# Kernel optimization log

Hardware: AMD Instinct MI355X
Metric: run time of the kernel (lower is better)

Reference implementation:

```python
import math
import jax
import jax.numpy as jnp
from jax import lax

D_MODEL = 2048
BATCH = 2
SEQ = 8192
DEPTH = 4

GRID_W = 64
CTX_LEN = 256
A_HEADS = 8
A_HEAD_DIM = 128
A_WIDTH = A_HEADS * A_HEAD_DIM
B_HEADS = 8
B_HEAD_DIM = 128
B_WIDTH = B_HEADS * B_HEAD_DIM
SHORT_CONV = 4
CHUNK = 64
RNN_WIDTH = D_MODEL
RNN_BLOCKS = 8
RNN_BLOCK = RNN_WIDTH // RNN_BLOCKS
RNN_CONV = 4
RG_C = 8.0
FFN_HIDDEN = ((8 * D_MODEL + 3 * 256 - 1) // (3 * 256)) * 256
N_EVEN = (DEPTH + 1) // 2
N_ODD = DEPTH // 2
DN_ALPHA = (2 * DEPTH) ** 0.25
DN_BETA = (8 * DEPTH) ** -0.25
EPS = 1e-6
EVEN_SPLIT_SIZES = (A_WIDTH, A_WIDTH, A_WIDTH, A_WIDTH, A_WIDTH, B_WIDTH, B_WIDTH, B_WIDTH, B_WIDTH, 2 * B_HEADS, 2 * B_HEADS)
EVEN_IN = 5 * A_WIDTH + 4 * B_WIDTH + 4 * B_HEADS


def _layer_norm(x, g, b):
    xf = x.astype(jnp.float32)
    mu = jnp.mean(xf, axis=-1, keepdims=True)
    var = jnp.mean(jnp.square(xf - mu), axis=-1, keepdims=True)
    return ((xf - mu) * lax.rsqrt(var + EPS) * g + b).astype(x.dtype)


def _rms_heads(o, w):
    of = o.astype(jnp.float32)
    of = of * lax.rsqrt(jnp.mean(jnp.square(of), axis=-1, keepdims=True) + EPS)
    return (of.reshape(o.shape[:2] + (-1,)) * w).astype(o.dtype)


def _l2norm(t):
    tf = t.astype(jnp.float32)
    return (tf * lax.rsqrt(jnp.sum(jnp.square(tf), axis=-1, keepdims=True) + EPS)).astype(t.dtype)


def _dwconv(x, w):
    k_w = w.shape[0]
    t_len = x.shape[1]
    left = k_w // 2
    xp = jnp.pad(x, ((0, 0), (left, k_w - 1 - left), (0, 0)))
    out = xp[:, 0:t_len] * w[0]
    for k in range(1, k_w):
        out = out + xp[:, k:k + t_len] * w[k]
    return out


def _split_cols(p, sizes):
    out, start = [], 0
    for s in sizes:
        out.append(p[..., start:start + s])
        start += s
    return out


def _to_chunks(t):
    bsz, t_len = t.shape[:2]
    t = t.reshape((bsz, t_len // CHUNK, CHUNK) + t.shape[2:])
    return jnp.swapaxes(jnp.moveaxis(t, 1, 0), 2, 3)


def _from_chunks(o):
    o = jnp.moveaxis(jnp.swapaxes(o, 2, 3), 0, 1)
    return o.reshape((o.shape[0], -1) + o.shape[3:])


def _hgrn2_scan(q, k, log_f, v, s0):
    dt = v.dtype
    q, k, log_f, v = (_to_chunks(t.astype(jnp.float32)) for t in (q, k, log_f, v))
    g_cum = jnp.cumsum(log_f, axis=-2)
    causal = jnp.tril(jnp.ones((CHUNK, CHUNK), dtype=bool))

    def step(s, inp):
        qc, kc, gc, vc = inp
        diff = gc[..., :, None, :] - gc[..., None, :, :]
        decay = jnp.exp(jnp.where(causal[:, :, None], diff, -jnp.inf))
        scores = jnp.einsum('bhtc,bhsc,bhtsc->bhts', qc, kc, decay)
        o = jnp.einsum('bhtc,bhcv->bhtv', qc * jnp.exp(gc), s) + jnp.einsum('bhts,bhsv->bhtv', scores, vc)
        g_last = gc[..., -1:, :]
        s = jnp.exp(g_last[..., 0, :])[..., None] * s + jnp.einsum('bhsc,bhsv->bhcv', kc * jnp.exp(g_last - gc), vc)
        return s, o

    s_final, o = lax.scan(step, s0, (q, k, g_cum, v))
    return _from_chunks(o).astype(dt), s_final


def _gdn_scan(q, k, v, g, beta, s0):
    dt = v.dtype
    dv = v.shape[-1]
    q, k, v, g, beta = (_to_chunks(t.astype(jnp.float32)) for t in (q, k, v, g, beta))
    g_cum = jnp.cumsum(g, axis=-1)
    causal = jnp.tril(jnp.ones((CHUNK, CHUNK), dtype=bool))
    strict = jnp.tril(jnp.ones((CHUNK, CHUNK), dtype=bool), -1)
    decay = jnp.exp(jnp.where(causal, g_cum[..., :, None] - g_cum[..., None, :], -jnp.inf))
    kb = k * beta[..., None]
    a_mat = jnp.where(strict, jnp.einsum('nbhtd,nbhsd->nbhts', kb, k) * decay, 0.0)
    rhs = jnp.concatenate([v * beta[..., None], kb * jnp.exp(g_cum)[..., None]], axis=-1)
    sol = lax.linalg.triangular_solve(jnp.eye(CHUNK, dtype=jnp.float32) + a_mat, rhs, left_side=True, lower=True)
    u, w = sol[..., :dv], sol[..., dv:]
    attn = jnp.einsum('nbhtd,nbhsd->nbhts', q, k) * decay

    def step(s, inp):
        qc, kc, gc, uc, wc, ac = inp
        v_new = uc - jnp.einsum('bhtc,bhcv->bhtv', wc, s)
        o = jnp.einsum('bhtc,bhcv->bhtv', qc * jnp.exp(gc)[..., None], s) + jnp.einsum('bhts,bhsv->bhtv', ac, v_new)
        g_last = gc[..., -1:]
        s = jnp.exp(g_last)[..., None] * s + jnp.einsum('bhsc,bhsv->bhcv', kc * jnp.exp(g_last - gc)[..., None], v_new)
        return s, o

    s_final, o = lax.scan(step, s0, (q, k, g_cum, u, w, attn))
    return _from_chunks(o).astype(dt), s_final


def _linear_scan(log_a, b, h0):
    dt = b.dtype
    a = jnp.exp(log_a.astype(jnp.float32))
    b = b.astype(jnp.float32)
    b = b.at[:, 0].add(a[:, 0] * h0)

    def combine(left, right):
        return left[0] * right[0], right[0] * left[1] + right[1]

    _, h = lax.associative_scan(combine, (a, b), axis=1)
    return h.astype(dt), h[:, -1]


def _bidir(scan_fn, ctx_fwd, ctx_bwd, lat_fwd, lat_bwd, s0):
    rev = lambda args: tuple(jnp.flip(t, axis=1) for t in args)
    oc_f, sc_f = scan_fn(*ctx_fwd, s0)
    ol_f, _ = scan_fn(*lat_fwd, sc_f)
    oc_b, sc_b = scan_fn(*rev(ctx_bwd), s0)
    ol_b, _ = scan_fn(*rev(lat_bwd), sc_b)
    return oc_f + jnp.flip(oc_b, axis=1), ol_f + jnp.flip(ol_b, axis=1)


def _even_prep(h, w_in, conv_w, a_log, dt_bias, lb):
    bsz, t_len = h.shape[:2]
    heads = lambda t, n: t.reshape(bsz, t_len, n, -1)
    aq, ai, af_fwd, af_bwd, ag, bq, bk, bv, bz, ba, bb = _split_cols(h @ w_in, EVEN_SPLIT_SIZES)
    a_q = heads(jax.nn.silu(aq), A_HEADS) * A_HEAD_DIM ** -0.5
    a_v = heads(ai, A_HEADS)
    hgrn = []
    for f_pre in (af_fwd, af_bwd):
        log_f = heads(jnp.log(lb + (1.0 - lb) * jax.nn.sigmoid(f_pre)), A_HEADS)
        hgrn.append((a_q, -jnp.expm1(log_f), log_f, a_v))
    qkv = jax.nn.silu(_dwconv(jnp.concatenate([bq, bk, bv], axis=-1), conv_w))
    bq, bk, bv = jnp.split(qkv, 3, axis=-1)
    b_q = _l2norm(heads(bq, B_HEADS)) * B_HEAD_DIM ** -0.5
    b_k = _l2norm(heads(bk, B_HEADS))
    b_v = heads(bv, B_HEADS)
    g = -jnp.exp(a_log) * jax.nn.softplus(ba.reshape(bsz, t_len, 2, B_HEADS) + dt_bias)
    beta = jax.nn.sigmoid(bb.reshape(bsz, t_len, 2, B_HEADS))
    gdn = [(b_q, b_k, b_v, g[:, :, d], beta[:, :, d]) for d in range(2)]
    return hgrn, gdn, ag, bz


def _even_mixer(hx, hc, w_in, conv_w, a_log, dt_bias, lb, norm_a, norm_b, w_out, need_ctx):
    bsz = hx.shape[0]
    hgrn_x, gdn_x, ag_x, bz_x = _even_prep(hx, w_in, conv_w, a_log, dt_bias, lb)
    hgrn_c, gdn_c, ag_c, bz_c = _even_prep(hc, w_in, conv_w, a_log, dt_bias, lb)
    s0_a = jnp.zeros((bsz, A_HEADS, A_HEAD_DIM, A_HEAD_DIM), jnp.float32)
    s0_b = jnp.zeros((bsz, B_HEADS, B_HEAD_DIM, B_HEAD_DIM), jnp.float32)
    oa_c, oa_x = _bidir(_hgrn2_scan, hgrn_c[0], hgrn_c[1], hgrn_x[0], hgrn_x[1], s0_a)
    ob_c, ob_x = _bidir(_gdn_scan, gdn_c[0], gdn_c[1], gdn_x[0], gdn_x[1], s0_b)

    def merge(oa, ob, ag, bz):
        ya = _rms_heads(oa, norm_a) * jax.nn.silu(ag)
        yb = _rms_heads(ob, norm_b) * jax.nn.silu(bz)
        return jnp.concatenate([ya, yb], axis=-1) @ w_out

    yx = merge(oa_x, ob_x, ag_x, bz_x)
    yc = merge(oa_c, ob_c, ag_c, bz_c) if need_ctx else None
    return yx, yc


def _odd_prep(h, w_in, conv_w, conv_b, gate_w, gate_b, lam):
    bsz, t_len = h.shape[:2]
    y_br, x_br = jnp.split(h @ w_in, 2, axis=-1)
    xc = _dwconv(x_br, conv_w) + conv_b
    gates = jnp.einsum('btnk,dgnkj->dgbtnj', xc.reshape(bsz, t_len, RNN_BLOCKS, RNN_BLOCK), gate_w)
    gates = gates.reshape(2, 2, bsz, t_len, RNN_WIDTH) + gate_b[:, :, None, None, :]
    r = jax.nn.sigmoid(gates[:, 0])
    i = jax.nn.sigmoid(gates[:, 1])
    log_a = -RG_C * r * jax.nn.softplus(-lam)[:, None, None, :]
    b = jnp.sqrt(-jnp.expm1(2.0 * log_a)) * (i * xc)
    return jax.nn.gelu(y_br), [(log_a[d], b[d]) for d in range(2)]


def _odd_mixer(hx, hc, w_in, conv_w, conv_b, gate_w, gate_b, lam, w_out, need_ctx):
    bsz, n_tok = hx.shape[:2]
    rows = n_tok // GRID_W
    hx_col = hx.reshape(bsz, rows, GRID_W, -1).transpose(0, 2, 1, 3).reshape(bsz, n_tok, -1)
    gx, dx = _odd_prep(hx_col, w_in, conv_w, conv_b, gate_w, gate_b, lam)
    gc, dc = _odd_prep(hc, w_in, conv_w, conv_b, gate_w, gate_b, lam)
    h0 = jnp.zeros((bsz, RNN_WIDTH), jnp.float32)
    rc, rx = _bidir(_linear_scan, dc[0], dc[1], dx[0], dx[1], h0)
    yx = ((gx * rx) @ w_out).reshape(bsz, GRID_W, rows, -1).transpose(0, 2, 1, 3).reshape(bsz, n_tok, -1)
    yc = (gc * rc) @ w_out if need_ctx else None
    return yx, yc


def _ffn(h, w_gu, w_down):
    gte, up = jnp.split(h @ w_gu, 2, axis=-1)
    return (jax.nn.silu(gte) * up) @ w_down


def _modulation(cond, w, b):
    return jnp.split(jax.nn.silu(cond) @ w + b, 6, axis=-1)


def setup_inputs(seed: int = 0) -> dict:
    key = jax.random.key(seed)
    ks = jax.random.split(key, 32)
    f32 = jnp.float32
    nrm = lambda i, shape, s: jax.random.normal(ks[i], shape, f32) * s
    a_log = jnp.log(jax.random.uniform(ks[20], (N_EVEN, 2, B_HEADS), f32, 1.0, 16.0))
    dt = jnp.exp(jax.random.uniform(ks[21], (N_EVEN, 2, B_HEADS), f32, math.log(1e-3), math.log(1e-1)))
    dt_bias = dt + jnp.log(-jnp.expm1(-dt))
    a_pow = jax.random.uniform(ks[22], (N_ODD, 2, RNN_WIDTH), f32, 0.9, 0.999) ** (1.0 / RG_C)
    lam = jnp.log(a_pow) - jnp.log1p(-a_pow)
# ... rest of the reference not shown
```

## Files before the change

kernel.hip:

```cpp
#include <hip/hip_runtime.h>
#include <cstdio>
#include <cstdint>
#ifndef MK_ONE_LAUNCH
#define MK_ONE_LAUNCH 1
#endif
namespace pg8 {
#define PG8_LAS __attribute__((address_space(3)))
typedef unsigned short bf16_t;
typedef short bf16x8 __attribute__((ext_vector_type(8)));
typedef float f32x4 __attribute__((ext_vector_type(4)));
typedef unsigned u32x4 __attribute__((ext_vector_type(4)));
typedef unsigned u32x2 __attribute__((ext_vector_type(2)));
constexpr int BM = 256, BK = 64, HALF = 128, HTB = HALF * BK * 2  , STAGE_BYTES = 8 * HTB, NXCD = 8, WGM = 8;
__host__ __device__ __forceinline__ int lds_byte(int r, int c) { const int st = (r >> 4) * 2 + (c >> 5), rr = r & 15, cc = c & 31, ob = rr * 64 + cc * 2; return st * 1024 + (ob ^ (((ob >> 9) & 1) << 5)); }
__host__ __device__ __forceinline__ void stage_rc(int b, int& R, int& C) { const int st = b / 1024, sb = b % 1024, swz = sb ^ (((sb >> 9) & 1) << 5); R = (st >> 1) * 16 + swz / 64; C = (st & 1) * 32 + (swz % 64) / 2; }
__host__ __device__ __forceinline__ int perm32(int rho) { const int n = rho >> 4, i = rho & 15; return 8 * (i >> 2) + 4 * n + (i & 3); }

struct Unit { int pm, pn, ka; };
struct Gemm { const bf16_t* A; const bf16_t* Bt; int M, N, K, lda, ldb; };

struct StaticOrder {
    int nM, nN, nwg, G, c;
    __host__ __device__ void init(int M, int N, int G_, int c_) { nM = M / BM; nN = N / BM; nwg = nM * nN; G = G_; c = c_; }
    __host__ __device__ bool next(int i, Unit& u) const {
// ... 767 lines not shown
#pragma unroll
        for (int hh = 0; hh < 2; ++hh) { f32x4 ddv;
#pragma unroll
            for (int j = 0; j < 4; ++j) { const int idx = 4 * hh + j; const float lf = fv[hh][j], gc = row_prefix(lf), gl = __shfl(gc, (lane & 48) | 15);
                const float eg = __expf(gc), einv = __builtin_amdgcn_rcpf(eg), f = __expf(lf), dd = __expf(gl);
                const unsigned qw = qv[hh][j >> 1]; const float q = (j & 1) ? bfhi(qw) : bflo(qw);
                qt[idx] = q * eg; kh[idx] = (1.f - f) * einv; ddv[j] = dd;
                hk[((2 * s + hh) * 64 + 4 * g + j) * 4] = (bf16)f2bf(kh[idx] * dd); }
            if (i == 0) *(f32x4*)(rec + HD_OFF + (32 * s + 16 * hh + 4 * g) * 4) = ddv; }
        const bf16x8 Qf = mk8(cvtpk(qt[0], qt[1]), cvtpk(qt[2], qt[3]), cvtpk(qt[4], qt[5]), cvtpk(qt[6], qt[7]));
        const bf16x8 Kf = mk8(cvtpk(kh[0], kh[1]), cvtpk(kh[2], kh[3]), cvtpk(kh[4], kh[5]), cvtpk(kh[6], kh[7]));
        *(bf16x8*)(rec + HQ_OFF + (s * 64 + lane) * 16) = Qf;
        pacc = MFMA32(Kf, Qf, pacc);
    }
    float p[4];
#pragma unroll
    for (int r = 0; r < 4; ++r) p[r] = (4 * g + r <= i) ? pacc[r] : 0.f;
    *(bf16x4*)(rec + HP_OFF + lane * 8) = mk4(cvtpk(p[0], p[1]), cvtpk(p[2], p[3]));
}

__device__ __forceinline__ void gdn_s1(int chh, int lane, unsigned char* ws) {
    const int chain = chh / NCHUNK, ci = chh - chain * NCHUNK, b = chain >> 4, h = (chain >> 1) & 7, dir = chain & 1, i = lane & 15, g = lane >> 4;
    const int row = seq_row(b, dir, ci * 16 + i), row0 = seq_row(b, dir, ci * 16), stp = dir ? -1 : 1;
    const float* GB = (const float*)(ws + WS_GB);
    const float gval = GB[(size_t)row * 32 + dir * 8 + h], beta = GB[(size_t)row * 32 + 16 + dir * 8 + h];
    const float gc = row_prefix(gval), gl = __shfl(gc, (lane & 48) | 15), eg = __expf(gc), ekl = __expf(gl - gc);
    const bf16* qrow = (const bf16*)(ws + WS_QB) + (size_t)row * AW + h * 128 + 4 * g;
    const bf16* krow = (const bf16*)(ws + WS_KB) + (size_t)row * AW + h * 128 + 4 * g;
    unsigned char* rec = ws + WS_GREC + (size_t)chh * GREC;
    f32x4 kkacc = {0.f, 0.f, 0.f, 0.f}, qkacc = {0.f, 0.f, 0.f, 0.f};
#pragma unroll
    for (int s = 0; s < 4; ++s) {
        u32x2 qv[2], kv[2];
#pragma unroll
        for (int hh = 0; hh < 2; ++hh) { qv[hh] = *(const u32x2*)(qrow + 32 * s + 16 * hh); kv[hh] = *(const u32x2*)(krow + 32 * s + 16 * hh); }
        const bf16x8 Kf = mk8(kv[0].x, kv[0].y, kv[1].x, kv[1].y), Qf = mk8(qv[0].x, qv[0].y, qv[1].x, qv[1].y);
        kkacc = MFMA32(Kf, Kf, kkacc);
        qkacc = MFMA32(Kf, Qf, qkacc);
        unsigned qs[4];
#pragma unroll
        for (int w = 0; w < 4; ++w) { const unsigned qw = qv[w >> 1][w & 1]; qs[w] = cvtpk(bflo(qw) * eg, bfhi(qw) * eg); }
        *(bf16x8*)(rec + GQ_OFF + (s * 64 + lane) * 16) = mk8(qs[0], qs[1], qs[2], qs[3]);
    }
    float att[4], Areg[4];
#pragma unroll
    for (int r = 0; r < 4; ++r) { const float gcs = __shfl(gc, 4 * g + r), bts = __shfl(beta, 4 * g + r);
        att[r] = (4 * g + r <= i) ? qkacc[r] * __expf(gc - gcs) : 0.f;
        Areg[r] = (i < 4 * g + r) ? bts * kkacc[r] * __expf(gcs - gc) : 0.f; }
    *(bf16x4*)(rec + GAT_OFF + lane * 8) = mk4(cvtpk(att[0], att[1]), cvtpk(att[2], att[3]));
    if (lane == 0) *(float*)(rec + GAL_OFF) = __expf(gl);
    float xu[16][2], xw[16][2], kt[16][2];
    const bf16* vcol = (const bf16*)(ws + WS_VB) + h * 128 + 2 * lane; const bf16* kcol = (const bf16*)(ws + WS_KB) + h * 128 + 2 * lane;
#pragma unroll
    for (int t = 0; t < 16; ++t) { const size_t ro = (size_t)(row0 + stp * t) * AW; const unsigned vv = *(const unsigned*)(vcol + ro), kv = *(const unsigned*)(kcol + ro);
        const float bt = rdlane(beta, t), egt = rdlane(eg, t), et = rdlane(ekl, t), k0 = bflo(kv), k1 = bfhi(kv);
        xu[t][0] = bt * bflo(vv); xu[t][1] = bt * bfhi(vv); xw[t][0] = bt * egt * k0; xw[t][1] = bt * egt * k1; kt[t][0] = k0 * et; kt[t][1] = k1 * et; }
#pragma unroll
    for (int t = 1; t < 16; ++t)
#pragma unroll
        for (int s = 0; s < t; ++s) { const float a = rdlane(Areg[t & 3], s + 16 * (t >> 2));
            xu[t][0] -= a * xu[s][0]; xu[t][1] -= a * xu[s][1]; xw[t][0] -= a * xw[s][0]; xw[t][1] -= a * xw[s][1]; }
#pragma unroll
    for (int e = 0; e < 2; ++e) { const int c = 2 * lane + e, t16 = c >> 4, m = c & 15;
        const int ks = c >> 5, slot = 4 * ((c >> 4) & 1) + (c & 3), gq = (c >> 2) & 3;
#pragma unroll
        for (int gp = 0; gp < 4; ++gp) {
            *(u32x2*)(rec + GU_OFF + ((t16 * 64 + m + 16 * gp) * 4) * 2) = (u32x2){cvtpk(xu[4 * gp][e], xu[4 * gp + 1][e]), cvtpk(xu[4 * gp + 2][e], xu[4 * gp + 3][e])};
            *(u32x2*)(rec + GK_OFF + ((t16 * 64 + m + 16 * gp) * 4) * 2) = (u32x2){cvtpk(kt[4 * gp][e], kt[4 * gp + 1][e]), cvtpk(kt[4 * gp + 2][e], kt[4 * gp + 3][e])}; }
#pragma unroll
        for (int t = 0; t < 16; ++t) *(bf16*)(rec + GW_OFF + (((ks * 64 + t + 16 * gq) * 8) + slot) * 2) = (bf16)f2bf(xw[t][e]); }
}
__device__ __forceinline__ void ph_even_s1(Frame& F, const Args& a) {
    for (int chh = F.gw; chh < NCHH; chh += F.NGW) {
#ifndef EXP_B
        hgrn_s1(chh, F.lane, a.ws);
#endif
#ifndef EXP_A
        gdn_s1(chh, F.lane, a.ws);
#endif
    }
}

typedef float f32x2v __attribute__((ext_vector_type(2)));
constexpr int S2_NR = 4, S2_SLOT = 13824, S2_TB = 65536, S2_ORING = S2_NR * S2_SLOT, S2_CTL = S2_ORING + 4096, S2_SCR = S2_CTL + 256, PFD = 12;
static_assert(S2_SCR + 512 + 1024 <= S2_TB && 2 * S2_TB <= RING_BYTES, "S2 LDS map");
#define S2_SPIN(cond) do { while (cond) __builtin_amdgcn_s_sleep(1); asm volatile("" ::: "memory"); } while (0)
#define DMA16(g, l) __builtin_amdgcn_global_load_lds((const unsigned*)(g), (LAS unsigned*)(l), 16, 0, 0)
#define DMA4(g, l) __builtin_amdgcn_global_load_lds((const unsigned*)(g), (LAS unsigned*)(l), 4, 0, 0)
template <int MIXER> __device__ __forceinline__ void s2_toucher(int chain, int vs, int lane, unsigned char* ws, LAS unsigned char* tb) {
    const int b = chain >> 4, h = (chain >> 1) & 7, dir = chain & 1, stp = dir ? -1 : 1;
    constexpr int RS = MIXER == 0 ? GREC : HREC;
    const unsigned char* recs = ws + (MIXER == 0 ? WS_GREC : WS_HREC) + (size_t)chain * NCHUNK * RS;
    const bf16* va = (const bf16*)(ws + WS_VA) + h * 128 + vs * 16;
    volatile LAS unsigned* ctl = (volatile LAS unsigned*)(tb + S2_CTL);
#pragma unroll 1
    for (int c = 0; c < NCHUNK; ++c) {
        S2_SPIN((int)ctl[1] + PFD < c);
        const unsigned char* rp = recs + (size_t)c * RS;
        if (MIXER == 0) {
            DMA4(rp + lane * 64, tb + S2_SCR); DMA4(rp + 4096 + lane * 64, tb + S2_SCR + 256); DMA4(rp + 8192 + lane * 64, tb + S2_SCR);
            DMA4(lane < 8 ? rp + GU_OFF + vs * 512 + lane * 64 : rp + GAT_OFF + (lane & 15) * 64, tb + S2_SCR + 256);
        } else {
            DMA4(rp + lane * 64, tb + S2_SCR); DMA4(rp + 4096 + lane * 64, tb + S2_SCR + 256);
            DMA4(lane < 16 ? rp + 8192 + lane * 64 : (const unsigned char*)(va + (size_t)(seq_row(b, dir, c * 16) + stp * (lane & 15)) * AW), tb + S2_SCR);
        }
    }
}
__device__ __forceinline__ void s2_flusher(int mixer, int chain, int vs, int lane, unsigned char* ws, LAS unsigned char* tb) {
    const int b = chain >> 4, h = (chain >> 1) & 7, dir = chain & 1, stp = dir ? -1 : 1, t = lane >> 2, vq = lane & 3;
    bf16* o = (bf16*)(ws + (mixer == 0 ? WS_OB : WS_OA)) + (size_t)dir * M * AW + h * 128 + vs * 16 + 4 * vq;
    volatile LAS unsigned* ctl = (volatile LAS unsigned*)(tb + S2_CTL);
#pragma unroll 1
    for (int c = 0; c < NCHUNK; ++c) {
        S2_SPIN((int)ctl[2] <= c);
        const LAS unsigned short* sl = (const LAS unsigned short*)(tb + S2_ORING + (c & 7) * 512) + t;
        const unsigned a0 = sl[(4 * vq + 0) * 16], a1 = sl[(4 * vq + 1) * 16], a2 = sl[(4 * vq + 2) * 16], a3 = sl[(4 * vq + 3) * 16];
        *(u32x2*)(o + (size_t)(seq_row(b, dir, c * 16) + stp * t) * AW) = (u32x2){a0 | (a1 << 16), a2 | (a3 << 16)};
        asm volatile("s_waitcnt lgkmcnt(0)" ::: "memory");
        if (lane == 0) ctl[3] = (unsigned)(c + 1);
    }
}
#define S2_PUBLISH_O(c_, Ov, fl_) do { if ((int)(fl_) < (c_) - 7) S2_SPIN((int)ctl[3] < (c_) - 7); \
        *(LAS u32x2*)(tb + S2_ORING + ((c_) & 7) * 512 + (lane & 15) * 32 + g * 8) = (u32x2){cvtpk((Ov)[0], (Ov)[1]), cvtpk((Ov)[2], (Ov)[3])}; \
        asm volatile("" ::: "memory"); if (lane == 0) ctl[2] = (unsigned)((c_) + 1); } while (0)
#define S2_PACK_SB() do { _Pragma("unroll") for (int s = 0; s < 4; ++s) Sb[s] = mk8(cvtpk(S[2 * s][0], S[2 * s][1]), cvtpk(S[2 * s][2], S[2 * s][3]), cvtpk(S[2 * s + 1][0], S[2 * s + 1][1]), cvtpk(S[2 * s + 1][2], S[2 * s + 1][3])); } while (0)
struct HSet { bf16x8 q[4]; bf16x4 k[8]; bf16x4 p; bf16x4 v; f32x2v dpre; };
__device__ __forceinline__ void hgrn_ld(HSet& R, const unsigned char* rec, const bf16* va, int row0, int stp, int lane, int g) {
    const unsigned l16 = (unsigned)lane * 16u, l8 = (unsigned)lane * 8u;
#pragma unroll
    for (int s = 0; s < 4; ++s) R.q[s] = *(const bf16x8*)(rec + HQ_OFF + s * 1024 + l16);
#pragma unroll
    for (int t = 0; t < 8; ++t) R.k[t] = *(const bf16x4*)(rec + HK_OFF + t * 512 + l8);
    R.p = *(const bf16x4*)(rec + HP_OFF + l8); R.dpre = *(const f32x2v*)(rec + HD_OFF + l8);
#pragma unroll
    for (int j = 0; j < 4; ++j) R.v[j] = (short)va[(size_t)(row0 + stp * (4 * g + j)) * AW];
}
__device__ __forceinline__ void hgrn_s2c(int chain, int vs, int lane, unsigned char* ws, LAS unsigned char* tb) {
    const int b = chain >> 4, h = (chain >> 1) & 7, dir = chain & 1, g = lane >> 4, stp = dir ? -1 : 1;
    const bf16* va = (const bf16*)(ws + WS_VA) + h * 128 + vs * 16 + (lane & 15);
    const unsigned char* recs = ws + WS_HREC + (size_t)chain * NCHUNK * HREC;
    volatile LAS unsigned* ctl = (volatile LAS unsigned*)(tb + S2_CTL);
    f32x4 S[8]; bf16x8 Sb[4];
#pragma unroll
    for (int t = 0; t < 8; ++t) S[t] = (f32x4){0.f, 0.f, 0.f, 0.f};
#pragma unroll
    for (int s = 0; s < 4; ++s) Sb[s] = mk8(0u, 0u, 0u, 0u);
    HSet A, B;
    hgrn_ld(A, recs, va, seq_row(b, dir, 0), stp, lane, g);
#define HG_STEP(R, Rn, c_) do { const int cn_ = min((c_) + 1, NCHUNK - 1); \
        LAS unsigned char* ld_ = tb + S2_SCR + 512 + ((c_) & 1) * 512; \
        *(LAS f32x2v*)(ld_ + lane * 8) = R.dpre; const unsigned fl_ = ctl[3]; \
        f32x4 dv[8]; _Pragma("unroll") for (int t = 0; t < 8; ++t) dv[t] = *(const LAS f32x4*)(ld_ + (16 * t + 4 * g) * 4); \
        __builtin_amdgcn_s_waitcnt(0x0F70); \
        hgrn_ld(Rn, recs + (size_t)cn_ * HREC, va, seq_row(b, dir, cn_ * 16), stp, lane, g); \
        f32x4 O = {0.f, 0.f, 0.f, 0.f}; \
        _Pragma("unroll") for (int s = 0; s < 4; ++s) O = MFMA32(R.q[s], Sb[s], O); \
        _Pragma("unroll") for (int t = 0; t < 8; ++t) S[t] = S[t] * dv[t]; \
        O = MFMA16(R.p, R.v, O); \
        _Pragma("unroll") for (int t = 0; t < 8; ++t) S[t] = MFMA16(R.k[t], R.v, S[t]); \
        if (lane == 0) ctl[1] = (unsigned)((c_) + 1); \
        S2_PACK_SB(); S2_PUBLISH_O(c_, O, fl_); } while (0)
#pragma unroll 1
    for (int c = 0; c < NCHUNK; c += 2) { HG_STEP(A, B, c); HG_STEP(B, A, c + 1); }
#undef HG_STEP
}
struct GSet { bf16x8 w[4], q[4]; bf16x4 k[8]; bf16x4 at; u32x2 u; float al; };
__device__ __forceinline__ void gdn_ld(GSet& R, const unsigned char* rec, int vs, int lane) {
    const unsigned l16 = (unsigned)lane * 16u, l8 = (unsigned)lane * 8u;
#pragma unroll
    for (int s = 0; s < 4; ++s) { R.w[s] = *(const bf16x8*)(rec + GW_OFF + s * 1024 + l16); R.q[s] = *(const bf16x8*)(rec + GQ_OFF + s * 1024 + l16); }
#pragma unroll
    for (int t = 0; t < 8; ++t) R.k[t] = *(const bf16x4*)(rec + GK_OFF + t * 512 + l8);
    R.at = *(const bf16x4*)(rec + GAT_OFF + l8); R.u = *(const u32x2*)(rec + GU_OFF + vs * 512 + l8); R.al = *(const float*)(rec + GAL_OFF);
}
__device__ __forceinline__ void gdn_s2c(int chain, int vs, int lane, unsigned char* ws, LAS unsigned char* tb) {
    const int g = lane >> 4;
    const unsigned char* recs = ws + WS_GREC + (size_t)chain * NCHUNK * GREC;
    volatile LAS unsigned* ctl = (volatile LAS unsigned*)(tb + S2_CTL);
    f32x4 S[8]; bf16x8 Sb[4];
#pragma unroll
    for (int t = 0; t < 8; ++t) S[t] = (f32x4){0.f, 0.f, 0.f, 0.f};
#pragma unroll
    for (int s = 0; s < 4; ++s) Sb[s] = mk8(0u, 0u, 0u, 0u);
    GSet A, B;
    gdn_ld(A, recs, vs, lane);
#define GD_STEP(R, Rn, c_) do { const int cn_ = min((c_) + 1, NCHUNK - 1); const unsigned fl_ = ctl[3]; \
        __builtin_amdgcn_s_waitcnt(0x0F70);        \
        gdn_ld(Rn, recs + (size_t)cn_ * GREC, vs, lane); \
        f32x4 WS_ = {0.f, 0.f, 0.f, 0.f}, O = {0.f, 0.f, 0.f, 0.f}; \
        _Pragma("unroll") for (int s = 0; s < 4; ++s) WS_ = MFMA32(R.w[s], Sb[s], WS_); \
        _Pragma("unroll") for (int s = 0; s < 4; ++s) O = MFMA32(R.q[s], Sb[s], O); \
        _Pragma("unroll") for (int t = 0; t < 8; ++t) S[t] = S[t] * R.al; \
        const bf16x4 Vn = mk4(cvtpk(bflo(R.u.x) - WS_[0], bfhi(R.u.x) - WS_[1]), cvtpk(bflo(R.u.y) - WS_[2], bfhi(R.u.y) - WS_[3])); \
        O = MFMA16(R.at, Vn, O); \
        _Pragma("unroll") for (int t = 0; t < 8; ++t) S[t] = MFMA16(R.k[t], Vn, S[t]); \
        if (lane == 0) ctl[1] = (unsigned)((c_) + 1); \
        S2_PACK_SB(); S2_PUBLISH_O(c_, O, fl_); } while (0)
#pragma unroll 1
    for (int c = 0; c < NCHUNK; c += 2) { GD_STEP(A, B, c); GD_STEP(B, A, c + 1); }
#undef GD_STEP
}
__device__ __forceinline__ void ph_even_s2(Frame& F, const Args& a) {
    const int bx = blockIdx.x, vcu = (F.G % 8 == 0) ? (bx % 8) * (F.G / 8) + bx / 8 : bx;
    const int role = F.wave >> 1, ts = F.wave & 1;
    LAS unsigned char* tb = F.lds + RING_OFF + ts * S2_TB;
    for (int tp = vcu; tp < 256; tp += F.G) {
        if (F.tid < 128) ((LAS unsigned*)(F.lds + RING_OFF + (F.tid >> 6) * S2_TB + S2_CTL))[F.tid & 63] = 0u;
        __syncthreads();
        const int task = 2 * tp + ts, mixer = task >> 8, chain = (task >> 3) & 31, vs = task & 7;
        if (role == 0) { if (mixer == 0) gdn_s2c(chain, vs, F.lane, a.ws, tb); else hgrn_s2c(chain, vs, F.lane, a.ws, tb); }
        else if (role == 1) { if (mixer == 0) s2_toucher<0>(chain, vs, F.lane, a.ws, tb); else s2_toucher<1>(chain, vs, F.lane, a.ws, tb); }
        else if (role == 2) s2_flusher(mixer, chain, vs, F.lane, a.ws, tb);
        __syncthreads();
    }
}
constexpr int N_PHASES = 3 + 10 * DEPTH;
__host__ __device__ constexpr bool phase_used(int ph) { return true; }

__global__ void __launch_bounds__(NTHREADS, 2) fwd(Args args) {
    extern __shared__ __attribute__((aligned(16))) unsigned char lds[];
    Frame F;
    F.lds = (LAS unsigned char*)lds; F.tid = threadIdx.x; F.lane = F.tid & 63; F.wave = __builtin_amdgcn_readfirstlane(F.tid >> 6);
    F.G = gridDim.x; F.gw = F.wave * F.G + blockIdx.x; F.NGW = F.G * NWAVES;
    for (int u = F.tid; u < (LDS_BYTES - LDSCTL_OFF) / 4; u += NTHREADS) ((LAS unsigned*)(F.lds + LDSCTL_OFF))[u] = 0u;
    __syncthreads();
    const int lo = args.ph_lo, hi = args.ph_hi; const bool multi = (hi - lo) > 1;
    unsigned char* ws = args.ws;
    XcdBarrier bar; bar.bar = (unsigned*)(ws + WS_CTL) + CW_BAR; bar.x = 0; bar.st = nullptr;
    if (multi) bar = xcd_barrier_post((unsigned*)(ws + WS_CTL) + CW_BAR, (volatile LAS unsigned*)(F.lds + MISC_OFF) + 8);
#ifndef PH_SITES
#define PH_SITES 0x3ffff
#endif
#define SITE(n) ((PH_SITES >> (n)) & 1)
#ifndef PROBE_MASK
#define PROBE_MASK 0
#endif
#define REPS(n) (((PROBE_MASK >> (n)) & 1) ? 2 : 1)
#define IN(k) (lo <= (k) && (k) < hi)
#define LAUNDER() do { asm volatile("" : "+v"(F.tid), "+v"(F.lane)); } while (0)
#define SEAM() do { if (multi) xcd_barrier(bar); } while (0)
    bf16* HX = (bf16*)(ws + WS_HX); bf16* MIX = (bf16*)(ws + WS_MIX); float* XA = (float*)(ws + WS_XA); float* Z = (float*)(ws + WS_Z); bf16* ACT = (bf16*)(ws + WS_ACT);
    LAS unsigned char* ring = F.lds + RING_OFF;

    if (SITE(0) && IN(0)) { _Pragma("unroll 1") for (int rep_ = 0; rep_ < REPS(0); ++rep_) { LAUNDER(); ph_prologue(F, args); } SEAM(); }
    if (SITE(1) && IN(1)) { _Pragma("unroll 1") for (int rep_ = 0; rep_ < REPS(1); ++rep_) { LAUNDER(); ph_modreduce(F, args); } SEAM(); }
    if (SITE(2) && IN(2)) { _Pragma("unroll 1") for (int rep_ = 0; rep_ < REPS(2); ++rep_) { LAUNDER(); ph_mod0(F, args); } SEAM(); }
#pragma unroll 1
    for (int l = 0; l < DEPTH; ++l) {
        const int base = 3 + 10 * l, j = l >> 1; const bool last = (l == DEPTH - 1); const int Mo = last ? MX : M;
        const float* MODL = (const float*)(ws + WS_MOD) + (size_t)l * 3 * 12288;
        if ((l & 1) == 0) {
            if (SITE(3) && IN(base + 0)) { _Pragma("unroll 1") for (int rep_ = 0; rep_ < REPS(3); ++rep_) {
                pg8::Gemm g{HX, (const bf16*)(ws + WS_WINE + j * SZ_WINE), M, NE_INP, D, D, D}; pg8::StaticOrder S; S.init(M, NE_INP, F.G, (int)blockIdx.x);
                EpiEven1 E{(bf16*)(ws + WS_QA), (bf16*)(ws + WS_VA), (bf16*)(ws + WS_GA), (bf16*)(ws + WS_ZB), (bf16*)(ws + WS_QKVB), (float*)(ws + WS_LF), (float*)(ws + WS_GB),
                           (const float*)(ws + WS_LB) + j * AW, args.in[12] + j * 16, args.in[13] + j * 16};
                pg8::gemm_phase<EpiEven1, pg8::StaticOrder, true, true>(ring, g, S, E); } SEAM(); }
            if (SITE(4) && IN(base + 1)) { _Pragma("unroll 1") for (int rep_ = 0; rep_ < REPS(4); ++rep_) { LAUNDER(); ph_conv<0>(F, args, j); } SEAM(); }
            if (SITE(5) && IN(base + 2)) { _Pragma("unroll 1") for (int rep_ = 0; rep_ < REPS(5); ++rep_) { LAUNDER(); ph_even_s1(F, args); } SEAM(); }
            if (SITE(17) && IN(base + 3)) { _Pragma("unroll 1") for (int rep_ = 0; rep_ < REPS(17); ++rep_) { LAUNDER(); ph_even_s2(F, args); } SEAM(); }
            if (SITE(6) && IN(base + 4)) { _Pragma("unroll 1") for (int rep_ = 0; rep_ < REPS(6); ++rep_) { LAUNDER(); ph_merge(F, args, j); } SEAM(); }
        } else {
            if (SITE(7) && IN(base + 0)) { _Pragma("unroll 1") for (int rep_ = 0; rep_ < REPS(7); ++rep_) {
                pg8::Gemm g{HX, (const bf16*)(ws + WS_WINO + j * SZ_WINO), M, 2 * D, D, D, D}; pg8::StaticOrder S; S.init(M, 2 * D, F.G, (int)blockIdx.x);
                EpiOdd1 E{(bf16*)(ws + WS_GY), (bf16*)(ws + WS_XBR)};
                pg8::gemm_phase<EpiOdd1, pg8::StaticOrder, true, true>(ring, g, S, E); } SEAM(); }
            if (SITE(8) && IN(base + 1)) { _Pragma("unroll 1") for (int rep_ = 0; rep_ < REPS(8); ++rep_) { LAUNDER(); ph_conv<1>(F, args, j); } SEAM(); }
            if (SITE(9) && IN(base + 2)) { _Pragma("unroll 1") for (int rep_ = 0; rep_ < REPS(9); ++rep_) {
                pg8::Gemm g{(const bf16*)(ws + WS_XC), (const bf16*)(ws + WS_WGATE + j * SZ_WGATE), M, 8192, 256, D, 256}; pg8::GateOrder S; S.init(M, F.G, (int)blockIdx.x);
                EpiGates E{(const bf16*)(ws + WS_XC), (unsigned*)(ws + WS_AB), args.in[22] + (size_t)j * 4 * D, args.in[23] + (size_t)j * 2 * D};
                pg8::gemm_phase<EpiGates, pg8::GateOrder, true, true>(ring, g, S, E); } SEAM(); }
            if (SITE(10) && IN(base + 3)) { _Pragma("unroll 1") for (int rep_ = 0; rep_ < REPS(10); ++rep_) { LAUNDER(); ph_odd_l1(F, args); } SEAM(); }
            if (SITE(11) && IN(base + 4)) { _Pragma("unroll 1") for (int rep_ = 0; rep_ < REPS(11); ++rep_) { LAUNDER(); ph_odd_l3(F, args); } SEAM(); }
        }
        if (SITE(12) && IN(base + 5)) { _Pragma("unroll 1") for (int rep_ = 0; rep_ < REPS(12); ++rep_) {
            pg8::Gemm g{MIX, (const bf16*)((l & 1) ? ws + WS_WOUTO + j * SZ_WSQ : ws + WS_WOUTE + j * SZ_WSQ), Mo, D, D, D, D}; pg8::StaticOrder S; S.init(Mo, D, F.G, (int)blockIdx.x);
            EpiResid E{l == 0 ? args.in[0] : XA, l == 0 ? args.in[2] : XA + (size_t)MX * D, Z, MODL + 2 * D, l & 1};
            pg8::gemm_phase<EpiResid, pg8::StaticOrder, true, true>(ring, g, S, E); } SEAM(); }
        if (SITE(13) && IN(base + 6)) { _Pragma("unroll 1") for (int rep_ = 0; rep_ < REPS(13); ++rep_) { LAUNDER(); ph_ln(F, Z, Mo, args.in[6] + (size_t)(l * 2) * D, args.in[7] + (size_t)(l * 2) * D, nullptr, HX, MODL + 3 * D, MODL + 4 * D, 0); } SEAM(); }
        if (SITE(14) && IN(base + 7)) { _Pragma("unroll 1") for (int rep_ = 0; rep_ < REPS(14); ++rep_) {
            pg8::Gemm g{HX, (const bf16*)(ws + WS_WGU + l * SZ_WGU), Mo, 2 * FF, D, D, D}; pg8::StaticOrder S; S.init(Mo, 2 * FF, F.G, (int)blockIdx.x);
            EpiSwiGLU E{ACT};
            pg8::gemm_phase<EpiSwiGLU, pg8::StaticOrder, true, true>(ring, g, S, E); } SEAM(); }
        if (SITE(15) && IN(base + 8)) { _Pragma("unroll 1") for (int rep_ = 0; rep_ < REPS(15); ++rep_) {
            pg8::Gemm g{ACT, (const bf16*)(ws + WS_WDN + l * SZ_WDN), Mo, D, FF, FF, FF}; pg8::StaticOrder S; S.init(Mo, D, F.G, (int)blockIdx.x);
            EpiResid E{Z, Z + (size_t)MX * D, XA, MODL + 5 * D, 0};
            pg8::gemm_phase<EpiResid, pg8::StaticOrder, true, true>(ring, g, S, E); } SEAM(); }
        if (SITE(16) && IN(base + 9)) {
            const float* g1 = args.in[6] + (size_t)(l * 2 + 1) * D; const float* b1 = args.in[7] + (size_t)(l * 2 + 1) * D;
            LAUNDER(); if (last) ph_ln(F, XA, MX, g1, b1, args.out, nullptr, nullptr, nullptr, 0);
            else { LAUNDER(); ph_ln(F, XA, M, g1, b1, nullptr, HX, MODL + 3 * 12288, MODL + 3 * 12288 + D, (l + 1) & 1); SEAM(); } }
    }
#undef IN
#undef SEAM
}

extern "C" void kernel_launch(void* const* d_in, const int* in_sizes, int n_in, void* d_out, int out_size, void* d_ws, size_t ws_size, hipStream_t stream) {
    static int grid = 0;
    if (grid == 0) {
        if (n_in != 25 || in_sizes[0] != MX * D || out_size != MX * D || ws_size < WS_END) { fprintf(stderr, "kernel_launch: unexpected shapes (n_in %d, in0 %d, out %d, ws %zu < %zu); nothing launched\n", n_in, n_in > 0 ? in_sizes[0] : -1, out_size, ws_size, (size_t)WS_END); grid = -1; return; }
        int dev = 0, cus = 0, per_cu = 0;
        if (hipGetDevice(&dev) != hipSuccess || hipDeviceGetAttribute(&cus, hipDeviceAttributeMultiprocessorCount, dev) != hipSuccess) { grid = -1; return; }
        if (hipFuncSetAttribute((const void*)fwd, hipFuncAttributeMaxDynamicSharedMemorySize, LDS_BYTES) != hipSuccess) { fprintf(stderr, "kernel_launch: hipFuncSetAttribute failed\n"); grid = -1; return; }
        if (hipOccupancyMaxActiveBlocksPerMultiprocessor(&per_cu, (const void*)fwd, NTHREADS, LDS_BYTES) != hipSuccess || per_cu < 1) { fprintf(stderr, "kernel_launch: occupancy query says %d\n", per_cu); }
        (void)hipGetLastError();
        grid = cus;
    }
    if (grid < 0) return;
    if (hipMemsetAsync((char*)d_ws + WS_CTL, 0, CTL_ZERO_BYTES, stream) != hipSuccess) return;
    Args a{};
    for (int i = 0; i < 25; ++i) a.in[i] = (const float*)d_in[i];
    a.out = (float*)d_out; a.ws = (unsigned char*)d_ws;
#if MK_ONE_LAUNCH
    a.ph_lo = 0; a.ph_hi = N_PHASES;
    hipLaunchKernelGGL(fwd, dim3(grid), dim3(NTHREADS), LDS_BYTES, stream, a);
#else
    for (int ph = 0; ph < N_PHASES; ++ph) { if (!phase_used(ph)) continue; a.ph_lo = ph; a.ph_hi = ph + 1;
        hipLaunchKernelGGL(fwd, dim3(grid), dim3(NTHREADS), LDS_BYTES, stream, a); }
#endif
}
```

Measured before the change: 10.40 ms.

## Stage even-layer scan records into shared LDS ring via dedicated DMA loader waves

Result: faster. 10.06 ms (-3.3%).

```diff
diff --git a/kernel.hip b/kernel.hip
--- a/kernel.hip
+++ b/kernel.hip
@@ -873,135 +873,147 @@
 }
 
 typedef float f32x2v __attribute__((ext_vector_type(2)));
-constexpr int S2_NR = 4, S2_SLOT = 13824, S2_TB = 65536, S2_ORING = S2_NR * S2_SLOT, S2_CTL = S2_ORING + 4096, S2_SCR = S2_CTL + 256, PFD = 12;
-static_assert(S2_SCR + 512 + 1024 <= S2_TB && 2 * S2_TB <= RING_BYTES, "S2 LDS map");
+constexpr int S2_NR = 8, S2_SLOT = 14336, S2_ORING = S2_NR * S2_SLOT, S2_CTL = S2_ORING + 2 * 4096;
+static_assert(S2_CTL + 256 <= RING_BYTES, "S2 LDS map");
+constexpr int GS_ATT = 12288, GS_U = 12800, GS_AL = 13824;
+constexpr int HS_V = 9216;
 #define S2_SPIN(cond) do { while (cond) __builtin_amdgcn_s_sleep(1); asm volatile("" ::: "memory"); } while (0)
 #define DMA16(g, l) __builtin_amdgcn_global_load_lds((const unsigned*)(g), (LAS unsigned*)(l), 16, 0, 0)
 #define DMA4(g, l) __builtin_amdgcn_global_load_lds((const unsigned*)(g), (LAS unsigned*)(l), 4, 0, 0)
-template <int MIXER> __device__ __forceinline__ void s2_toucher(int chain, int vs, int lane, unsigned char* ws, LAS unsigned char* tb) {
+template <int MIXER, int L> __device__ __forceinline__ void s2_loader(int chain, int vs0, int lane, unsigned char* ws, LAS unsigned char* lds) {
     const int b = chain >> 4, h = (chain >> 1) & 7, dir = chain & 1, stp = dir ? -1 : 1;
     constexpr int RS = MIXER == 0 ? GREC : HREC;
+    constexpr int NP = MIXER == 0 ? (L < 2 ? 4 : 3) : (L == 0 ? 3 : (L == 1 ? 2 : 4));
     const unsigned char* recs = ws + (MIXER == 0 ? WS_GREC : WS_HREC) + (size_t)chain * NCHUNK * RS;
-    const bf16* va = (const bf16*)(ws + WS_VA) + h * 128 + vs * 16;
-    volatile LAS unsigned* ctl = (volatile LAS unsigned*)(tb + S2_CTL);
+    const bf16* va = (const bf16*)(ws + WS_VA) + h * 128 + (vs0 + (L & 1)) * 16;
+    volatile LAS unsigned* ctl = (volatile LAS unsigned*)(lds + S2_CTL);
 #pragma unroll 1
     for (int c = 0; c < NCHUNK; ++c) {
-        S2_SPIN((int)ctl[1] + PFD < c);
-        const unsigned char* rp = recs + (size_t)c * RS;
+        S2_SPIN((int)min(ctl[4], ctl[5]) + S2_NR <= c);
+        const unsigned char* r = recs + (size_t)c * RS; LAS unsigned char* slot = lds + (c & (S2_NR - 1)) * S2_SLOT;
         if (MIXER == 0) {
-            DMA4(rp + lane * 64, tb + S2_SCR); DMA4(rp + 4096 + lane * 64, tb + S2_SCR + 256); DMA4(rp + 8192 + lane * 64, tb + S2_SCR);
-            DMA4(lane < 8 ? rp + GU_OFF + vs * 512 + lane * 64 : rp + GAT_OFF + (lane & 15) * 64, tb + S2_SCR + 256);
+#pragma unroll
+            for (int p = L; p < 12; p += 4) DMA16(r + p * 1024 + lane * 16, slot + p * 1024);
+            if (L == 0) DMA16(lane < 32 ? r + GAT_OFF + lane * 16 : r + GU_OFF + vs0 * 512 + (lane - 32) * 16, slot + GS_ATT);
+            if (L == 1) DMA16(lane < 32 ? r + GU_OFF + (vs0 + 1) * 512 + lane * 16 : r + GAL_OFF + (lane & 15) * 16, slot + GS_U + 512);
         } else {
-            DMA4(rp + lane * 64, tb + S2_SCR); DMA4(rp + 4096 + lane * 64, tb + S2_SCR + 256);
-            DMA4(lane < 16 ? rp + 8192 + lane * 64 : (const unsigned char*)(va + (size_t)(seq_row(b, dir, c * 16) + stp * (lane & 15)) * AW), tb + S2_SCR);
+#pragma unroll
+            for (int p = L; p < 9; p += 4) DMA16(r + p * 1024 + lane * 16, slot + p * 1024);
+            if (L >= 2) { const bf16* vr = va + (size_t)(seq_row(b, dir, c * 16) + stp * (lane >> 2)) * AW + (lane & 3) * 2;
+                DMA4(vr, slot + HS_V + (L & 1) * 512); DMA4(vr + 8, slot + HS_V + (L & 1) * 512 + 256); }
         }
-    }
-}
-__device__ __forceinline__ void s2_flusher(int mixer, int chain, int vs, int lane, unsigned char* ws, LAS unsigned char* tb) {
+        if (c >= 3) { if (NP == 4) asm volatile("s_waitcnt vmcnt(12)" ::: "memory"); else if (NP == 3) asm volatile("s_waitcnt vmcnt(9)" ::: "memory"); else asm volatile("s_waitcnt vmcnt(6)" ::: "memory");
+                      if (lane == 0) ctl[L] = (unsigned)(c - 2); }
+    }
+    asm volatile("s_waitcnt vmcnt(0)" ::: "memory"); if (lane == 0) ctl[L] = (unsigned)NCHUNK;
+}
+__device__ __forceinline__ void s2_flusher(int mixer, int chain, int vs, int ts, int lane, unsigned char* ws, LAS unsigned char* lds) {
     const int b = chain >> 4, h = (chain >> 1) & 7, dir = chain & 1, stp = dir ? -1 : 1, t = lane >> 2, vq = lane & 3;
     bf16* o = (bf16*)(ws + (mixer == 0 ? WS_OB : WS_OA)) + (size_t)dir * M * AW + h * 128 + vs * 16 + 4 * vq;
-    volatile LAS unsigned* ctl = (volatile LAS unsigned*)(tb + S2_CTL);
+    volatile LAS unsigned* ctl = (volatile LAS unsigned*)(lds + S2_CTL);
 #pragma unroll 1
     for (int c = 0; c < NCHUNK; ++c) {
-        S2_SPIN((int)ctl[2] <= c);
-        const LAS unsigned short* sl = (const LAS unsigned short*)(tb + S2_ORING + (c & 7) * 512) + t;
+        S2_SPIN((int)ctl[6 + ts] <= c);
+        const LAS unsigned short* sl = (const LAS unsigned short*)(lds + S2_ORING + ts * 4096 + (c & 7) * 512) + t;
         const unsigned a0 = sl[(4 * vq + 0) * 16], a1 = sl[(4 * vq + 1) * 16], a2 = sl[(4 * vq + 2) * 16], a3 = sl[(4 * vq + 3) * 16];
         *(u32x2*)(o + (size_t)(seq_row(b, dir, c * 16) + stp * t) * AW) = (u32x2){a0 | (a1 << 16), a2 | (a3 << 16)};
         asm volatile("s_waitcnt lgkmcnt(0)" ::: "memory");
-        if (lane == 0) ctl[3] = (unsigned)(c + 1);
-    }
-}
-#define S2_PUBLISH_O(c_, Ov, fl_) do { if ((int)(fl_) < (c_) - 7) S2_SPIN((int)ctl[3] < (c_) - 7); \
-        *(LAS u32x2*)(tb + S2_ORING + ((c_) & 7) * 512 + (lane & 15) * 32 + g * 8) = (u32x2){cvtpk((Ov)[0], (Ov)[1]), cvtpk((Ov)[2], (Ov)[3])}; \
-        asm volatile("" ::: "memory"); if (lane == 0) ctl[2] = (unsigned)((c_) + 1); } while (0)
+        if (lane == 0) ctl[8 + ts] = (unsigned)(c + 1);
+    }
+}
+#define S2_PUBLISH_O(c_, Ov, fl_) do { if ((int)(fl_) < (c_) - 7) S2_SPIN((int)ctl[8 + ts] < (c_) - 7); \
+        *(LAS u32x2*)(lds + S2_ORING + ts * 4096 + ((c_) & 7) * 512 + (lane & 15) * 32 + g * 8) = (u32x2){cvtpk((Ov)[0], (Ov)[1]), cvtpk((Ov)[2], (Ov)[3])}; \
+        asm volatile("" ::: "memory"); if (lane == 0) ctl[6 + ts] = (unsigned)((c_) + 1); } while (0)
 #define S2_PACK_SB() do { _Pragma("unroll") for (int s = 0; s < 4; ++s) Sb[s] = mk8(cvtpk(S[2 * s][0], S[2 * s][1]), cvtpk(S[2 * s][2], S[2 * s][3]), cvtpk(S[2 * s + 1][0], S[2 * s + 1][1]), cvtpk(S[2 * s + 1][2], S[2 * s + 1][3])); } while (0)
-struct HSet { bf16x8 q[4]; bf16x4 k[8]; bf16x4 p; bf16x4 v; f32x2v dpre; };
-__device__ __forceinline__ void hgrn_ld(HSet& R, const unsigned char* rec, const bf16* va, int row0, int stp, int lane, int g) {
-    const unsigned l16 = (unsigned)lane * 16u, l8 = (unsigned)lane * 8u;
-#pragma unroll
-    for (int s = 0; s < 4; ++s) R.q[s] = *(const bf16x8*)(rec + HQ_OFF + s * 1024 + l16);
-#pragma unroll
-    for (int t = 0; t < 8; ++t) R.k[t] = *(const bf16x4*)(rec + HK_OFF + t * 512 + l8);
-    R.p = *(const bf16x4*)(rec + HP_OFF + l8); R.dpre = *(const f32x2v*)(rec + HD_OFF + l8);
-#pragma unroll
-    for (int j = 0; j < 4; ++j) R.v[j] = (short)va[(size_t)(row0 + stp * (4 * g + j)) * AW];
-}
-__device__ __forceinline__ void hgrn_s2c(int chain, int vs, int lane, unsigned char* ws, LAS unsigned char* tb) {
-    const int b = chain >> 4, h = (chain >> 1) & 7, dir = chain & 1, g = lane >> 4, stp = dir ? -1 : 1;
-    const bf16* va = (const bf16*)(ws + WS_VA) + h * 128 + vs * 16 + (lane & 15);
-    const unsigned char* recs = ws + WS_HREC + (size_t)chain * NCHUNK * HREC;
-    volatile LAS unsigned* ctl = (volatile LAS unsigned*)(tb + S2_CTL);
+#define S2_STAGED() ((int)min(min(ctl[0], ctl[1]), min(ctl[2], ctl[3])))
+#define S2_WAIT_STAGED(cn_) do { if (S2_STAGED() <= (cn_)) S2_SPIN(S2_STAGED() <= (cn_)); asm volatile("" ::: "memory"); } while (0)
+struct HSet { bf16x8 q[4]; bf16x4 k[8]; bf16x4 p; bf16x4 v; };
+__device__ __forceinline__ void hgrn_lds(HSet& R, const LAS unsigned char* sl, int ts, int lane, int g) {
+#pragma unroll
+    for (int s = 0; s < 4; ++s) R.q[s] = *(const LAS bf16x8*)(sl + HQ_OFF + (s * 64 + lane) * 16);
+#pragma unroll
+    for (int t = 0; t < 8; ++t) R.k[t] = *(const LAS bf16x4*)(sl + HK_OFF + (t * 64 + lane) * 8);
+    R.p = *(const LAS bf16x4*)(sl + HP_OFF + lane * 8);
+    const LAS unsigned short* vp = (const LAS unsigned short*)(sl + HS_V + ts * 512 + ((lane & 8) ? 256 : 0) + (lane & 7) * 2);
+#pragma unroll
+    for (int j = 0; j < 4; ++j) R.v[j] = (short)vp[(4 * g + j) * 8];
+}
+__device__ __forceinline__ void hgrn_s2c(int ts, int lane, LAS unsigned char* lds) {
+    const int g = lane >> 4;
+    volatile LAS unsigned* ctl = (volatile LAS unsigned*)(lds + S2_CTL);
     f32x4 S[8]; bf16x8 Sb[4];
 #pragma unroll
     for (int t = 0; t < 8; ++t) S[t] = (f32x4){0.f, 0.f, 0.f, 0.f};
 #pragma unroll
     for (int s = 0; s < 4; ++s) Sb[s] = mk8(0u, 0u, 0u, 0u);
     HSet A, B;
-    hgrn_ld(A, recs, va, seq_row(b, dir, 0), stp, lane, g);
-#define HG_STEP(R, Rn, c_) do { const int cn_ = min((c_) + 1, NCHUNK - 1); \
-        LAS unsigned char* ld_ = tb + S2_SCR + 512 + ((c_) & 1) * 512; \
-        *(LAS f32x2v*)(ld_ + lane * 8) = R.dpre; const unsigned fl_ = ctl[3]; \
-        f32x4 dv[8]; _Pragma("unroll") for (int t = 0; t < 8; ++t) dv[t] = *(const LAS f32x4*)(ld_ + (16 * t + 4 * g) * 4); \
-        __builtin_amdgcn_s_waitcnt(0x0F70); \
-        hgrn_ld(Rn, recs + (size_t)cn_ * HREC, va, seq_row(b, dir, cn_ * 16), stp, lane, g); \
+    S2_WAIT_STAGED(0);
+    hgrn_lds(A, lds, ts, lane, g);
+#define HG_STEP(R, Rn, c_) do { const int cn_ = (c_) + 1; const unsigned fl_ = ctl[8 + ts]; \
+        const LAS unsigned char* sl_ = lds + ((c_) & (S2_NR - 1)) * S2_SLOT; \
+        f32x4 dv[8]; _Pragma("unroll") for (int t = 0; t < 8; ++t) dv[t] = *(const LAS f32x4*)(sl_ + HD_OFF + (16 * t + 4 * g) * 4); \
         f32x4 O = {0.f, 0.f, 0.f, 0.f}; \
         _Pragma("unroll") for (int s = 0; s < 4; ++s) O = MFMA32(R.q[s], Sb[s], O); \
+        if (cn_ < NCHUNK) { S2_WAIT_STAGED(cn_); hgrn_lds(Rn, lds + (cn_ & (S2_NR - 1)) * S2_SLOT, ts, lane, g); } \
         _Pragma("unroll") for (int t = 0; t < 8; ++t) S[t] = S[t] * dv[t]; \
         O = MFMA16(R.p, R.v, O); \
         _Pragma("unroll") for (int t = 0; t < 8; ++t) S[t] = MFMA16(R.k[t], R.v, S[t]); \
-        if (lane == 0) ctl[1] = (unsigned)((c_) + 1); \
+        asm volatile("" ::: "memory"); if (lane == 0) ctl[4 + ts] = (unsigned)cn_;        \
         S2_PACK_SB(); S2_PUBLISH_O(c_, O, fl_); } while (0)
 #pragma unroll 1
     for (int c = 0; c < NCHUNK; c += 2) { HG_STEP(A, B, c); HG_STEP(B, A, c + 1); }
 #undef HG_STEP
 }
 struct GSet { bf16x8 w[4], q[4]; bf16x4 k[8]; bf16x4 at; u32x2 u; float al; };
-__device__ __forceinline__ void gdn_ld(GSet& R, const unsigned char* rec, int vs, int lane) {
-    const unsigned l16 = (unsigned)lane * 16u, l8 = (unsigned)lane * 8u;
-#pragma unroll
-    for (int s = 0; s < 4; ++s) { R.w[s] = *(const bf16x8*)(rec + GW_OFF + s * 1024 + l16); R.q[s] = *(const bf16x8*)(rec + GQ_OFF + s * 1024 + l16); }
-#pragma unroll
-    for (int t = 0; t < 8; ++t) R.k[t] = *(const bf16x4*)(rec + GK_OFF + t * 512 + l8);
-    R.at = *(const bf16x4*)(rec + GAT_OFF + l8); R.u = *(const u32x2*)(rec + GU_OFF + vs * 512 + l8); R.al = *(const float*)(rec + GAL_OFF);
-}
-__device__ __forceinline__ void gdn_s2c(int chain, int vs, int lane, unsigned char* ws, LAS unsigned char* tb) {
+__device__ __forceinline__ void gdn_lds(GSet& R, const LAS unsigned char* sl, int ts, int lane) {
+#pragma unroll
+    for (int s = 0; s < 4; ++s) { R.w[s] = *(const LAS bf16x8*)(sl + GW_OFF + (s * 64 + lane) * 16); R.q[s] = *(const LAS bf16x8*)(sl + GQ_OFF + (s * 64 + lane) * 16); }
+#pragma unroll
+    for (int t = 0; t < 8; ++t) R.k[t] = *(const LAS bf16x4*)(sl + GK_OFF + (t * 64 + lane) * 8);
+    R.at = *(const LAS bf16x4*)(sl + GS_ATT + lane * 8); R.u = *(const LAS u32x2*)(sl + GS_U + ts * 512 + lane * 8); R.al = *(const LAS float*)(sl + GS_AL);
+}
+__device__ __forceinline__ void gdn_s2c(int ts, int lane, LAS unsigned char* lds) {
     const int g = lane >> 4;
-    const unsigned char* recs = ws + WS_GREC + (size_t)chain * NCHUNK * GREC;
-    volatile LAS unsigned* ctl = (volatile LAS unsigned*)(tb + S2_CTL);
+    volatile LAS unsigned* ctl = (volatile LAS unsigned*)(lds + S2_CTL);
     f32x4 S[8]; bf16x8 Sb[4];
 #pragma unroll
     for (int t = 0; t < 8; ++t) S[t] = (f32x4){0.f, 0.f, 0.f, 0.f};
 #pragma unroll
     for (int s = 0; s < 4; ++s) Sb[s] = mk8(0u, 0u, 0u, 0u);
     GSet A, B;
-    gdn_ld(A, recs, vs, lane);
-#define GD_STEP(R, Rn, c_) do { const int cn_ = min((c_) + 1, NCHUNK - 1); const unsigned fl_ = ctl[3]; \
-        __builtin_amdgcn_s_waitcnt(0x0F70);        \
-        gdn_ld(Rn, recs + (size_t)cn_ * GREC, vs, lane); \
+    S2_WAIT_STAGED(0);
+    gdn_lds(A, lds, ts, lane);
+#define GD_STEP(R, Rn, c_) do { const int cn_ = (c_) + 1; const unsigned fl_ = ctl[8 + ts]; \
         f32x4 WS_ = {0.f, 0.f, 0.f, 0.f}, O = {0.f, 0.f, 0.f, 0.f}; \
         _Pragma("unroll") for (int s = 0; s < 4; ++s) WS_ = MFMA32(R.w[s], Sb[s], WS_); \
         _Pragma("unroll") for (int s = 0; s < 4; ++s) O = MFMA32(R.q[s], Sb[s], O); \
+        if (cn_ < NCHUNK) { S2_WAIT_STAGED(cn_); gdn_lds(Rn, lds + (cn_ & (S2_NR - 1)) * S2_SLOT, ts, lane); } \
         _Pragma("unroll") for (int t = 0; t < 8; ++t) S[t] = S[t] * R.al; \
         const bf16x4 Vn = mk4(cvtpk(bflo(R.u.x) - WS_[0], bfhi(R.u.x) - WS_[1]), cvtpk(bflo(R.u.y) - WS_[2], bfhi(R.u.y) - WS_[3])); \
         O = MFMA16(R.at, Vn, O); \
         _Pragma("unroll") for (int t = 0; t < 8; ++t) S[t] = MFMA16(R.k[t], Vn, S[t]); \
-        if (lane == 0) ctl[1] = (unsigned)((c_) + 1); \
+        asm volatile("" ::: "memory"); if (lane == 0) ctl[4 + ts] = (unsigned)cn_;        \
         S2_PACK_SB(); S2_PUBLISH_O(c_, O, fl_); } while (0)
 #pragma unroll 1
     for (int c = 0; c < NCHUNK; c += 2) { GD_STEP(A, B, c); GD_STEP(B, A, c + 1); }
 #undef GD_STEP
 }
-__device__ __forceinline__ void ph_even_s2(Frame& F, const Args& a) {
+__device__ __forceinline__ void ph_even_s2(Frame& F, const Args& a, int variant) {
     const int bx = blockIdx.x, vcu = (F.G % 8 == 0) ? (bx % 8) * (F.G / 8) + bx / 8 : bx;
-    const int role = F.wave >> 1, ts = F.wave & 1;
-    LAS unsigned char* tb = F.lds + RING_OFF + ts * S2_TB;
+    const int ts = F.wave & 1;
+    LAS unsigned char* lds = F.lds + RING_OFF;
     for (int tp = vcu; tp < 256; tp += F.G) {
-        if (F.tid < 128) ((LAS unsigned*)(F.lds + RING_OFF + (F.tid >> 6) * S2_TB + S2_CTL))[F.tid & 63] = 0u;
+        if (F.tid < 64) ((LAS unsigned*)(lds + S2_CTL))[F.tid] = 0u;
         __syncthreads();
-        const int task = 2 * tp + ts, mixer = task >> 8, chain = (task >> 3) & 31, vs = task & 7;
-        if (role == 0) { if (mixer == 0) gdn_s2c(chain, vs, F.lane, a.ws, tb); else hgrn_s2c(chain, vs, F.lane, a.ws, tb); }
-        else if (role == 1) { if (mixer == 0) s2_toucher<0>(chain, vs, F.lane, a.ws, tb); else s2_toucher<1>(chain, vs, F.lane, a.ws, tb); }
-        else if (role == 2) s2_flusher(mixer, chain, vs, F.lane, a.ws, tb);
+        const int mixer = tp >> 7, chain = (tp >> 2) & 31, vs0 = (tp & 3) * 2;
+        switch (F.wave) {
+            case 0: case 1: if (mixer == 0) gdn_s2c(ts, F.lane, lds); else hgrn_s2c(ts, F.lane, lds); break;
+            case 2: if (mixer == 0) s2_loader<0, 0>(chain, vs0, F.lane, a.ws, lds); else s2_loader<1, 0>(chain, vs0, F.lane, a.ws, lds); break;
+            case 3: if (mixer == 0) s2_loader<0, 1>(chain, vs0, F.lane, a.ws, lds); else s2_loader<1, 1>(chain, vs0, F.lane, a.ws, lds); break;
+            case 6: if (mixer == 0) s2_loader<0, 2>(chain, vs0, F.lane, a.ws, lds); else s2_loader<1, 2>(chain, vs0, F.lane, a.ws, lds); break;
+            case 7: if (mixer == 0) s2_loader<0, 3>(chain, vs0, F.lane, a.ws, lds); else s2_loader<1, 3>(chain, vs0, F.lane, a.ws, lds); break;
+            default: s2_flusher(mixer, chain, vs0 + ts, ts, F.lane, a.ws, lds); break;
+        }
         __syncthreads();
     }
 }
@@ -1048,7 +1060,7 @@
                 pg8::gemm_phase<EpiEven1, pg8::StaticOrder, true, true>(ring, g, S, E); } SEAM(); }
             if (SITE(4) && IN(base + 1)) { _Pragma("unroll 1") for (int rep_ = 0; rep_ < REPS(4); ++rep_) { LAUNDER(); ph_conv<0>(F, args, j); } SEAM(); }
             if (SITE(5) && IN(base + 2)) { _Pragma("unroll 1") for (int rep_ = 0; rep_ < REPS(5); ++rep_) { LAUNDER(); ph_even_s1(F, args); } SEAM(); }
-            if (SITE(17) && IN(base + 3)) { _Pragma("unroll 1") for (int rep_ = 0; rep_ < REPS(17); ++rep_) { LAUNDER(); ph_even_s2(F, args); } SEAM(); }
+            if (SITE(17) && IN(base + 3)) { _Pragma("unroll 1") for (int rep_ = 0; rep_ < REPS(17); ++rep_) { LAUNDER(); ph_even_s2(F, args, rep_); } SEAM(); }
             if (SITE(6) && IN(base + 4)) { _Pragma("unroll 1") for (int rep_ = 0; rep_ < REPS(6); ++rep_) { LAUNDER(); ph_merge(F, args, j); } SEAM(); }
         } else {
             if (SITE(7) && IN(base + 0)) { _Pragma("unroll 1") for (int rep_ = 0; rep_ < REPS(7); ++rep_) {
```
